# Performance work log

Hardware: AMD Instinct MI355X
Metric: run time of the kernel (lower is better)

## Reference

```python
"""Hybrid YOCO-style decoder trunk: short gated convolution layer(s) followed by forgetting-attention layer(s) that share one K/V.

Inputs:
  x            (BATCH, SEQ, D_MODEL) float32 residual-stream input
  meta         (N_META, D_MODEL) learned meta tokens prepended to every sequence
  ffn1_* / ffn2_*  stacked (DEPTH, ...) weights of the two macaron half-step SwiGLU FFNs
  ln_gain/ln_bias  (DEPTH, 3, D_MODEL) post-norm LayerNorm parameters
  conv_*       stacked (N_A, ...) short gated convolution mixer weights
  kv_w, f_bias shared key / value / forget-gate projection (computed once after the last A layer)
  attn_w_q/o   stacked (N_B, ...) per-layer query / output projections of the forgetting attention
Output: (BATCH, SEQ, D_MODEL); meta-token positions are dropped.
"""
import math
import jax, jax.numpy as jnp
from jax import lax

D_MODEL = 1024
BATCH = 2
SEQ = 8192
DEPTH = 2

N_META = 16
N_A = DEPTH // 2
N_B = DEPTH - N_A
N_HEADS = 8
HEAD_DIM = D_MODEL // N_HEADS
D_FF = 2816
CONV_WIDTH = 3
BLOCK = 128
PAD = (-N_META) % BLOCK
LN_EPS = 1e-5
DEEPNORM_ALPHA = (2 * DEPTH) ** 0.25
DEEPNORM_BETA = (8 * DEPTH) ** -0.25
NEG_INF = -1e30


def layer_norm(x, g, b):
    xf = x.astype(jnp.float32)
    mu = jnp.mean(xf, axis=-1, keepdims=True)
    var = jnp.mean(jnp.square(xf - mu), axis=-1, keepdims=True)
    y = (xf - mu) * lax.rsqrt(var + LN_EPS) * g.astype(jnp.float32) + b.astype(jnp.float32)
    return y.astype(x.dtype)


def swiglu(x, wg, wu, wd):
    return (jax.nn.silu(x @ wg) * (x @ wu)) @ wd


def short_conv(x, w_in, w_conv, w_out):
    bgate, cgate, val = jnp.split(x @ w_in, 3, axis=-1)
    u = cgate * val
    y = lax.conv_general_dilated(
        u, w_conv[:, None, :].astype(u.dtype),
        window_strides=(1,), padding=[(CONV_WIDTH - 1, 0)],
        dimension_numbers=("NWC", "WIO", "NWC"),
        feature_group_count=D_MODEL)
    return (bgate * y) @ w_out


def shared_kv(h, kv_w, f_bias):
    bsz, L, _ = h.shape
    kvf = h @ kv_w
    k = kvf[..., :D_MODEL].reshape(bsz, L, N_HEADS, HEAD_DIM)
    v = kvf[..., D_MODEL:2 * D_MODEL].reshape(bsz, L, N_HEADS, HEAD_DIM)
    f_logit = (kvf[..., 2 * D_MODEL:] + f_bias).astype(jnp.float32)
    log_f = jax.nn.log_sigmoid(f_logit)
    pad4 = ((0, 0), (PAD, 0), (0, 0), (0, 0))
    k = jnp.pad(k, pad4).transpose(0, 2, 1, 3)
    v = jnp.pad(v, pad4).transpose(0, 2, 1, 3)
    log_f = jnp.pad(log_f, ((0, 0), (PAD, 0), (0, 0)))
    c = jnp.cumsum(log_f, axis=1).transpose(0, 2, 1)
    return k, v, c


def forgetting_attention(h, w_q, w_o, k, v, c):
    bsz, L, _ = h.shape
    Lp = L + PAD
    n_blocks = Lp // BLOCK
    scale = 1.0 / math.sqrt(HEAD_DIM)
    q = (h @ w_q).reshape(bsz, L, N_HEADS, HEAD_DIM)
    q = jnp.pad(q, ((0, 0), (PAD, 0), (0, 0), (0, 0))).transpose(0, 2, 1, 3)
    k_pos = jnp.arange(Lp)

    def one_block(i):
        start = i * BLOCK
        qb = lax.dynamic_slice_in_dim(q, start, BLOCK, axis=2)
        cq = lax.dynamic_slice_in_dim(c, start, BLOCK, axis=2)
        s = jnp.einsum("bhqd,bhkd->bhqk", qb, k).astype(jnp.float32) * scale
        s = s + cq[..., :, None] - c[..., None, :]
        q_pos = start + jnp.arange(BLOCK)
        mask = (k_pos[None, :] <= q_pos[:, None]) & (k_pos[None, :] >= PAD)
        s = jnp.where(mask, s, NEG_INF)
        p = jax.nn.softmax(s, axis=-1)
        return jnp.einsum("bhqk,bhkd->bhqd", p.astype(v.dtype), v)

    o = lax.map(one_block, jnp.arange(n_blocks))
    o = o.transpose(1, 0, 3, 2, 4).reshape(bsz, Lp, D_MODEL)[:, PAD:]
    return o @ w_o


def setup_inputs(seed: int = 0) -> dict:
    key = jax.random.key(seed)
    ks = jax.random.split(key, 20)
    f32 = jnp.float32

    def nrm(k, shape, scale):
        return jax.random.normal(k, shape, f32) * scale

    d_s = D_MODEL ** -0.5
    f_s = D_FF ** -0.5
    x = nrm(ks[0], (BATCH, SEQ, D_MODEL), 1.0)
    meta = nrm(ks[1], (N_META, D_MODEL), 1.0)
    ffn1_wg = nrm(ks[2], (DEPTH, D_MODEL, D_FF), d_s)
    ffn1_wu = nrm(ks[3], (DEPTH, D_MODEL, D_FF), d_s)
    ffn1_wd = nrm(ks[4], (DEPTH, D_FF, D_MODEL), f_s * DEEPNORM_BETA)
    ffn2_wg = nrm(ks[5], (DEPTH, D_MODEL, D_FF), d_s)
    ffn2_wu = nrm(ks[6], (DEPTH, D_MODEL, D_FF), d_s)
    ffn2_wd = nrm(ks[7], (DEPTH, D_FF, D_MODEL), f_s * DEEPNORM_BETA)
    ln_gain = 1.0 + nrm(ks[8], (DEPTH, 3, D_MODEL), 0.02)
    ln_bias = nrm(ks[9], (DEPTH, 3, D_MODEL), 0.02)
    conv_w_in = nrm(ks[10], (N_A, D_MODEL, 3 * D_MODEL), d_s)
    conv_w = nrm(ks[11], (N_A, CONV_WIDTH, D_MODEL), CONV_WIDTH ** -0.5)
    conv_w_out = nrm(ks[12], (N_A, D_MODEL, D_MODEL), d_s * DEEPNORM_BETA)
    w_k = nrm(ks[13], (D_MODEL, D_MODEL), d_s)
    w_v = nrm(ks[14], (D_MODEL, D_MODEL), d_s * DEEPNORM_BETA)
    w_f = nrm(ks[15], (D_MODEL, N_HEADS), d_s * 0.5)
    kv_w = jnp.concatenate([w_k, w_v, w_f], axis=1)
    f_bias = 3.0 + nrm(ks[16], (N_HEADS,), 0.5)
    attn_w_q = nrm(ks[17], (N_B, D_MODEL, D_MODEL), d_s)
    attn_w_o = nrm(ks[18], (N_B, D_MODEL, D_MODEL), d_s * DEEPNORM_BETA)
    return {"x": x, "meta": meta,
            "ffn1_wg": ffn1_wg, "ffn1_wu": ffn1_wu, "ffn1_wd": ffn1_wd,
            "ffn2_wg": ffn2_wg, "ffn2_wu": ffn2_wu, "ffn2_wd": ffn2_wd,
            "ln_gain": ln_gain, "ln_bias": ln_bias,
            "conv_w_in": conv_w_in, "conv_w": conv_w, "conv_w_out": conv_w_out,
            "kv_w": kv_w, "f_bias": f_bias,
            "attn_w_q": attn_w_q, "attn_w_o": attn_w_o}


def reference(x, meta, ffn1_wg, ffn1_wu, ffn1_wd, ffn2_wg, ffn2_wu, ffn2_wd,
              ln_gain, ln_bias, conv_w_in, conv_w, conv_w_out, kv_w, f_bias,
              attn_w_q, attn_w_o):
    bsz = x.shape[0]
    h = jnp.concatenate(
        [jnp.broadcast_to(meta.astype(x.dtype)[None], (bsz, N_META, D_MODEL)), x], axis=1)
    k_sh = v_sh = c_sh = None
    for l in range(DEPTH):
        h = layer_norm(DEEPNORM_ALPHA * h + 0.5 * swiglu(h, ffn1_wg[l], ffn1_wu[l], ffn1_wd[l]),
                       ln_gain[l, 0], ln_bias[l, 0])
        if l < N_A:
            mix = short_conv(h, conv_w_in[l], conv_w[l], conv_w_out[l])
        else:
            j = l - N_A
            mix = forgetting_attention(h, attn_w_q[j], attn_w_o[j], k_sh, v_sh, c_sh)
        h = layer_norm(DEEPNORM_ALPHA * h + mix, ln_gain[l, 1], ln_bias[l, 1])
        h = layer_norm(DEEPNORM_ALPHA * h + 0.5 * swiglu(h, ffn2_wg[l], ffn2_wu[l], ffn2_wd[l]),
                       ln_gain[l, 2], ln_bias[l, 2])
        if l == N_A - 1:
            k_sh, v_sh, c_sh = shared_kv(h, kv_w, f_bias)
    return h[:, N_META:]
```

## Files before the change

kernel.hip:

```cpp
#include <hip/hip_runtime.h>
#include <hip/hip_bf16.h>
#include <hip/hip_cooperative_groups.h>
#include <cstdio>
#include <cstdint>
namespace cg = cooperative_groups;

namespace pg8 {
#define PG8_LAS __attribute__((address_space(3)))
typedef unsigned short bf16_t;
typedef short bf16x8 __attribute__((ext_vector_type(8)));
typedef float f32x4 __attribute__((ext_vector_type(4)));
typedef unsigned u32x4 __attribute__((ext_vector_type(4)));
constexpr int BM = 256, BK = 64, HALF = 128, HTB = HALF * BK * 2  , STAGE_BYTES = 8 * HTB, NXCD = 8, WGM = 8;

__host__ __device__ __forceinline__ int lds_byte(int r, int c) { const int st = (r >> 4) * 2 + (c >> 5), rr = r & 15, cc = c & 31, ob = rr * 64 + cc * 2; return st * 1024 + (ob ^ (((ob >> 9) & 1) << 5)); }
__host__ __device__ __forceinline__ void stage_rc(int b, int& R, int& C) { const int st = b / 1024, sb = b % 1024, swz = sb ^ (((sb >> 9) & 1) << 5); R = (st >> 1) * 16 + swz / 64; C = (st & 1) * 32 + (swz % 64) / 2; }
__host__ __device__ __forceinline__ int perm32(int rho) { const int n = rho >> 4, i = rho & 15; return 8 * (i >> 2) + 4 * n + (i & 3); }

struct Unit { int pm, pn; };
struct Gemm { const bf16_t* A; const bf16_t* Bt; int M, N, K; };

struct StaticOrder {
    int nM, nN, nwg, G, c;
    __host__ __device__ void init(int M, int N, int G_, int c_) { nM = M / BM; nN = N / BM; nwg = nM * nN; G = G_; c = c_; }
// ... 309 lines not shown
        asm volatile("s_waitcnt lgkmcnt(0)" ::: "memory"); SBAR();                 \
        o[d0] = __builtin_amdgcn_mfma_f32_32x32x16_bf16(pa0, (bf16x8){l0[0], l0[1], l0[2], l0[3], h0[0], h0[1], h0[2], h0[3]}, o[d0], 0, 0, 0);   \
        o[d0] = __builtin_amdgcn_mfma_f32_32x32x16_bf16(pa1, (bf16x8){l1[0], l1[1], l1[2], l1[3], h1[0], h1[1], h1[2], h1[3]}, o[d0], 0, 0, 0);   \
        o[d0] = __builtin_amdgcn_mfma_f32_32x32x16_bf16(pa2, (bf16x8){l2[0], l2[1], l2[2], l2[3], h2[0], h2[1], h2[2], h2[3]}, o[d0], 0, 0, 0);   \
        o[d0] = __builtin_amdgcn_mfma_f32_32x32x16_bf16(pa3, (bf16x8){l3[0], l3[1], l3[2], l3[3], h3[0], h3[1], h3[2], h3[3]}, o[d0], 0, 0, 0); } while (0)
    PV_D0(0); PV_D0(1); PV_D0(2); PV_D0(3);
#undef PV_D0
#undef TRRD
}

template <class TIn, class TOut> struct BlockRef { const TIn* Q; const TIn* K; const TIn* V; TOut* O; const float* CB; int P0; };
template <class TIn> struct Seam {
    bf16x8 qr[8];
    bf16x8 st_v0, st_v1, st_k0, st_k1; f32x4 sf0, sf1, sf2, sf3;
    f32x4 tq[16];
};
__device__ __forceinline__ int swa_jlo(int P0, int W) { const int lowk = P0 - W + 1; return lowk > 0 ? lowk / KVBLK : 0; }
#define ROW(p, k0, rr) ((p) + (size_t)((k0) + (rr)) * D + sc)
#define VMW() asm volatile("s_waitcnt vmcnt(0)" ::: "memory")
#define VMWN(n) asm volatile("s_waitcnt vmcnt(%0)" :: "i"(n) : "memory")
#define SLOAD_H(Kp, Vp, k0) do { S.st_v0 = load8<TIn>(ROW(Vp, k0, sr)); S.st_v1 = load8<TIn>(ROW(Vp, k0, 32 + sr));              \
                         S.st_k0 = load8<TIn>(ROW(Kp, k0, sr)); S.st_k1 = load8<TIn>(ROW(Kp, k0, 32 + sr)); } while (0)
#define SWRITE_HK(bf) do { *(bf16x8*)(K_lds + (bf) * SHM_K + kws) = S.st_k0; *(bf16x8*)(K_lds + (bf) * SHM_K + kws + 32 * 256) = S.st_k1; } while (0)
#define SWRITE_HV(bf) do { *(bf16x8*)(V_lds + (bf) * SHM_V + vst0) = S.st_v0; *(bf16x8*)(V_lds + (bf) * SHM_V + vst1) = S.st_v1; } while (0)
#define SWRITE_H(bf) do { SWRITE_HV(bf); SWRITE_HK(bf); } while (0)
#define SLOAD_F(p, k0) do { S.sf0 = *(const f32x4*)ROW(p, k0, sr); S.sf1 = *(const f32x4*)(ROW(p, k0, sr) + 4);                \
                            S.sf2 = *(const f32x4*)ROW(p, k0, 32 + sr); S.sf3 = *(const f32x4*)(ROW(p, k0, 32 + sr) + 4); } while (0)
#define SWRITE_KF(bf) do { *(bf16x8*)(K_lds + (bf) * SHM_K + kws) = pack8(S.sf0, S.sf1); *(bf16x8*)(K_lds + (bf) * SHM_K + kws + 32 * 256) = pack8(S.sf2, S.sf3); } while (0)
#define SWRITE_VF(bf) do { *(bf16x8*)(V_lds + (bf) * SHM_V + vst0) = pack8(S.sf0, S.sf1); *(bf16x8*)(V_lds + (bf) * SHM_V + vst1) = pack8(S.sf2, S.sf3); } while (0)
template <class TIn, class TOut>
__device__ __forceinline__ void causal_swa_prime(const BlockRef<TIn, TOut>& cur, int W, char* lds, Seam<TIn>& S) {
    constexpr bool F32 = same_t<TIn, float>::v;
    int tid_ = threadIdx.x; asm volatile("" : "+v"(tid_));
    const int tid = tid_, wid = __builtin_amdgcn_readfirstlane(tid >> 6), lane = tid & 63, r32 = lane & 31, hi = lane >> 5;
    const int sr = tid >> 4, sc = (tid & 15) * 8, kws = KSWZ(sr, sc * 2); char* K_lds = lds + 2 * SHM_V;
    const int kb0 = swa_jlo(cur.P0, W) * KVBLK;
    for (int d0 = 0; d0 < 8; ++d0) S.qr[d0] = load8<TIn>(cur.Q + (size_t)(wid * QBLK + r32) * D + d0 * 16 + hi * 8);
    if constexpr (F32) { SLOAD_F((const float*)cur.K, kb0); VMW(); SWRITE_KF(0); SBAR(); SLOAD_F((const float*)cur.V, kb0); }
    else { SLOAD_H(cur.K, cur.V, kb0); VMW(); SWRITE_HK(0); }
    __syncthreads();
}
template <class TIn, class TOut>
__device__ __forceinline__ void causal_swa_block(const BlockRef<TIn, TOut>& cur, const BlockRef<TIn, TOut>& nxt, int skv, int W, char* lds, Seam<TIn>& S) {
    constexpr bool F32 = same_t<TIn, float>::v;
    int tid_ = threadIdx.x; asm volatile("" : "+v"(tid_));
    const int tid = tid_, wid = __builtin_amdgcn_readfirstlane(tid >> 6), lane = tid & 63, r32 = lane & 31, hi = lane >> 5;
    const int j_lo = swa_jlo(cur.P0, W);
    int j_hi = (cur.P0 + QB - 1) / KVBLK + 1; if (j_hi > skv / KVBLK) j_hi = skv / KVBLK;
    const int NT = j_hi - j_lo;
    const int kbn = swa_jlo(nxt.P0, W) * KVBLK;
    const int qlo = cur.P0 + wid * QBLK, qm = qlo + r32 - 4 * hi;
    char* V_lds = lds; char* K_lds = lds + 2 * SHM_V;
    float* ws = (float*)(lds + 2 * SHM_V + 2 * SHM_K) + wid * 64; float* li_l = ws, * al_l = ws + 32;
    float m_reg = -1e30f, l_reg = 0; f32x16 o[4] = {};
    const ALAS float* cbl = (const ALAS float*)(lds + 2 * SHM_V + 2 * SHM_K + NW * 64 * 4);
    { const int nk4 = j_hi * (KVBLK / 4); for (int i = tid; i < nk4; i += 64 * NW) ((ALAS f32x4*)cbl)[i] = ((const f32x4*)cur.CB)[i]; __syncthreads(); }
    const int sr = tid >> 4, sc = (tid & 15) * 8, vst0 = v_st(sr, sc), vst1 = v_st(32 + sr, sc), kws = KSWZ(sr, sc * 2);
    const int vb0 = (int)(uintptr_t)V_lds + v_rd_base(lane);
    const TIn* Kh = cur.K; const TIn* Vh = cur.V;
#define RESC(a) do { if (__any((a) < 1.f)) { if (hi == 0) al_l[r32] = (a); asm volatile("s_waitcnt lgkmcnt(0)" ::: "memory");              \
                     for (int d_ = 0; d_ < 4; ++d_) for (int r = 0; r < 16; ++r) o[d_][r] *= al_l[crow(r, hi)]; } } while (0)
#define KBASE(t) ((j_lo + (t)) * KVBLK)
#define CBT(t) (cbl + KBASE(t) + 4 * hi)
#define ACT(t) (KBASE(t) <= qlo + QBLK - 1 && KBASE(t) + KVBLK - 1 >= qlo - W + 1)
#define MASKT(P0_, P1_, t) do { const int kb_ = KBASE(t); if ((!SK || ACT(t)) && (kb_ + KVBLK - 1 > qlo || kb_ <= qlo + QBLK - 1 - W)) mask_tile(P0_, P1_, qm - kb_, (unsigned)W); } while (0)
    constexpr int NQL = F32 ? 16 : 8;
    constexpr bool SK = WSKIP && !F32;
#define SEAM_K0() do { VMWN(NQL); if constexpr (F32) { SWRITE_KF(0); SBAR(); SLOAD_F((const float*)nxt.V, kbn); } else { SWRITE_HK(0); } SBAR(); } while (0)
    f32x16 pA0, pA1, pB0, pB1; float mnA, mnB, alA, alB; bf16x8 pa0, pa1, pa2, pa3;
    if constexpr (F32) { VMW(); SWRITE_VF(0); SBAR(); } else { SWRITE_HV(0); SBAR(); }
    if (NT > 1) { if constexpr (F32) SLOAD_F((const float*)Kh, KBASE(1)); else SLOAD_H(Kh, Vh, KBASE(1)); }
    SBAR(); qkt<0, SK>(pA0, pA1, K_lds, r32, hi, S.qr, ACT(0), CBT(0));
    if constexpr (F32) { if (NT > 1) { VMW(); SWRITE_KF(1); SBAR(); SLOAD_F((const float*)Vh, KBASE(1)); } }
    MASKT(pA0, pA1, 0); partialSM(pA0, pA1, m_reg, mnA, alA);
    if (NT > 1) { VMW(); if constexpr (F32) { SWRITE_VF(1); SBAR(); if (NT > 2) SLOAD_F((const float*)Kh, KBASE(2)); } else SWRITE_H(1); }
    __syncthreads();
#define HALF_STEP(PX0, PX1, mnX, alX, PY0, PY1, alY, t, KB, VB, SB) do {                                                      \
        SBAR(); qkt<KB, SK>(PX0, PX1, K_lds, r32, hi, S.qr, ACT(t), CBT(t));                                             \
        finishSM(PY0, PY1, alY, l_reg, pa0, pa1, pa2, pa3); SBAR();                                                           \
        if ((t) + 1 < NT) { if constexpr (F32) { VMW(); SWRITE_KF(SB); SBAR(); SLOAD_F((const float*)Vh, KBASE((t) + 1)); }  \
                            else { SLOAD_H(Kh, Vh, KBASE((t) + 1)); } SBAR(); }                                               \
        pv_tile<VB, SK>(o, vb0, pa0, pa1, pa2, pa3, ACT((t) - 1)); MASKT(PX0, PX1, (t)); partialSM(PX0, PX1, m_reg, mnX, alX);                                        \
        __syncthreads();                                                                                                      \
        if ((t) + 1 < NT) { VMW(); if constexpr (F32) { SWRITE_VF(SB); SBAR(); if ((t) + 2 < NT) SLOAD_F((const float*)Kh, KBASE((t) + 2)); } \
                            else { SWRITE_H(SB); } }                                                                          \
        RESC(alX); __syncthreads(); } while (0)
    for (int t = 1; t + 1 < NT; t += 2) {
        HALF_STEP(pB0, pB1, mnB, alB, pA0, pA1, alA, t, 1, 0, 0);
        HALF_STEP(pA0, pA1, mnA, alA, pB0, pB1, alB, t + 1, 0, 1, 1);
    }
    const bool even = (NT & 1) == 0;
    if (even) { SBAR(); qkt<1, SK>(pB0, pB1, K_lds, r32, hi, S.qr, ACT(NT - 1), CBT(NT - 1)); SBAR(); }
#define QROW(e) (nxt.Q + (size_t)(wid * QBLK + r32) * D + ((e) >> 1) * 16 + hi * 8 + ((e) & 1) * 4)
    if constexpr (F32) { SLOAD_F((const float*)nxt.K, kbn); SBAR();
#pragma unroll
        for (int e = 0; e < 8; ++e) S.tq[e] = *(const f32x4*)QROW(e); }
    else { SLOAD_H(nxt.K, nxt.V, kbn); SBAR();
#pragma unroll
        for (int d0 = 0; d0 < 8; ++d0) S.qr[d0] = load8<TIn>(nxt.Q + (size_t)(wid * QBLK + r32) * D + d0 * 16 + hi * 8); }
    SBAR();
    finishSM(pA0, pA1, alA, l_reg, pa0, pa1, pa2, pa3); SBAR();
    if constexpr (F32) {
#pragma unroll
        for (int e = 8; e < 16; ++e) S.tq[e] = *(const f32x4*)QROW(e); SBAR(); }
#undef QROW
    pv_tile<0, SK>(o, vb0, pa0, pa1, pa2, pa3, ACT(even ? NT - 2 : NT - 1));
    if (even) { MASKT(pB0, pB1, NT - 1); partialSM(pB0, pB1, m_reg, mnB, alB); __syncthreads(); RESC(alB);
        finishSM(pB0, pB1, alB, l_reg, pa0, pa1, pa2, pa3); SBAR(); pv_tile<1, SK>(o, vb0, pa0, pa1, pa2, pa3, ACT(NT - 1)); }
    SBAR(); SEAM_K0();
    if (hi == 0) li_l[r32] = l_reg; asm volatile("s_waitcnt lgkmcnt(0)" ::: "memory");
    float rli[16];
#pragma unroll
    for (int r = 0; r < 16; ++r) rli[r] = __builtin_amdgcn_rcpf(li_l[crow(r, hi)]);
    TOut* Ow = cur.O + (size_t)(wid * QBLK) * OSTR;
#pragma unroll
    for (int r = 0; r < 16; ++r) { const int orow = crow(r, hi);
#pragma unroll
        for (int d0 = 0; d0 < 4; ++d0) { const float v = o[d0][r] * rli[r];
            if constexpr (same_t<TOut, float>::v) { Ow[(size_t)orow * OSTR + d0 * 32 + r32] = v; }
            else { const float vn = __shfl_xor(v, 1);
                   if ((r32 & 1) == 0) *(unsigned*)(Ow + (size_t)orow * OSTR + d0 * 32 + r32) = cvtpk(v, vn); } } }
    if constexpr (F32) {
#pragma unroll
        for (int d0 = 0; d0 < 8; ++d0) S.qr[d0] = pack8(S.tq[2 * d0], S.tq[2 * d0 + 1]); }
    __syncthreads();
#undef RESC
#undef KBASE
#undef CBT
#undef ACT
#undef MASKT
#undef SEAM_K0
#undef HALF_STEP
}
#undef ROW
#undef VMW
#undef VMWN
#undef SLOAD_H
#undef SWRITE_HK
#undef SWRITE_HV
#undef SWRITE_H
#undef SLOAD_F
#undef SWRITE_KF
#undef SWRITE_VF

#undef KSWZ
#undef SBAR
}

#define LAS __attribute__((address_space(3)))
typedef unsigned short bf16;
typedef float f32x4 __attribute__((ext_vector_type(4)));
typedef unsigned u32x4 __attribute__((ext_vector_type(4)));
typedef unsigned u32x2 __attribute__((ext_vector_type(2)));
constexpr int NWAVES = 8, NTHR = 512;
constexpr int DM = 1024, FF = 2816, TOK = 16384, MT = 16640, NMETA = 16, SEQ = 8192, NH = 8, KVPOS = 8256;
constexpr float LN_EPS = 1e-5f;
constexpr size_t MiB = 1u << 20;
constexpr size_t UPSZ = (size_t)2 * FF * DM, DNSZ = (size_t)DM * FF, SQ = (size_t)DM * DM;
constexpr size_t W_UP10 = 0, W_DN10 = W_UP10 + UPSZ, W_UP20 = W_DN10 + DNSZ, W_DN20 = W_UP20 + UPSZ, W_CIN = W_DN20 + DNSZ, W_COUT = W_CIN + 3 * SQ, W_KV = W_COUT + SQ,
                 W_UP11 = W_KV + 2 * SQ, W_DN11 = W_UP11 + UPSZ, W_UP21 = W_DN11 + DNSZ, W_DN21 = W_UP21 + UPSZ, W_Q = W_DN21 + DNSZ, W_O = W_Q + SQ, W_END = W_O + SQ;
constexpr size_t WS_W = 1 * MiB, WS_HB = 84 * MiB, WS_BIG = 117 * MiB, WS_V = 207 * MiB, WS_XM = 240 * MiB, WS_FLOG = 241 * MiB, WS_CB = 242 * MiB, WS_END = 243 * MiB;
static_assert(WS_W + W_END * 2 <= WS_HB && WS_HB + (size_t)MT * DM * 2 <= WS_BIG && WS_BIG + (size_t)MT * FF * 2 <= WS_V && WS_V + (size_t)2 * NH * KVPOS * 128 * 2 <= WS_XM, "ws map");
static_assert((size_t)2 * NH * KVPOS * 128 * 2 <= W_CIN * 2, "K overlay fits in the dead layer-0 FFN weights");
static_assert((size_t)(MT + NMETA) * NH * 4 <= MiB && (size_t)2 * NH * KVPOS * 4 <= MiB && (size_t)256 * DM * 4 <= MiB, "small buffers");
constexpr int LDS_PHASE = 131072, LDS_TOTAL = LDS_PHASE + 256;
static_assert(att::LDS_BYTES <= LDS_PHASE && pg8::STAGE_BYTES <= LDS_PHASE, "LDS");

struct Args { const float* in[17]; float* out; unsigned char* ws; };

__device__ __forceinline__ unsigned pk2(float lo, float hi) { return pg8::cvt_pk_bf16(lo, hi); }
__device__ __forceinline__ float wave_sum(float v) {
#pragma unroll
    for (int o = 1; o < 64; o <<= 1) v += __shfl_xor(v, o);
    return v;
}
__device__ __forceinline__ void tr_item(const float* W, int ldw, int K, int k0, int n0, bf16* WTrow0, LAS float* scr, int lane) {
#pragma unroll 8
    for (int i = 0; i < 32; ++i) { const int kk = 2 * i + (lane >> 5); scr[kk * 33 + (lane & 31)] = W[(size_t)(k0 + kk) * ldw + n0 + (lane & 31)]; }
    asm volatile("s_waitcnt lgkmcnt(0)" ::: "memory");
    const int c = lane & 7;
#pragma unroll
    for (int j = 0; j < 4; ++j) { const int n = (lane >> 3) + 8 * j; const LAS float* s = scr + (8 * c) * 33 + n;
        u32x4 o; o.x = pk2(s[0 * 33], s[1 * 33]); o.y = pk2(s[2 * 33], s[3 * 33]); o.z = pk2(s[4 * 33], s[5 * 33]); o.w = pk2(s[6 * 33], s[7 * 33]);
        *(u32x4*)(WTrow0 + (size_t)n * K + k0 + 8 * c) = o; }
    asm volatile("s_waitcnt lgkmcnt(0)" ::: "memory");
}
__device__ __forceinline__ int drow(int kind, int n0) {
    if (kind == 0) return n0;
    if (kind == 1) return (n0 >> 7) * 256 + (n0 & 127);
    if (kind == 2) return (n0 >> 7) * 256 + 128 + (n0 & 127);
    if (n0 < 1024) return 2048 + n0;
    if (n0 < 2048) { const int j = n0 - 1024; return (j >> 7) * 256 + (j & 127); }
    { const int j = n0 - 2048; return (j >> 7) * 256 + 128 + (j & 127); }
}
#define TR_TRY(Wp, ldw_, K_, N_, dst_, kind_) { const int cnt_ = ((K_) / 64) * ((N_) / 32); if (r < cnt_) { const int nblk_ = (N_) / 32, kb_ = r / nblk_, n0_ = (r % nblk_) * 32; \
        tr_item((Wp), (ldw_), (K_), kb_ * 64, n0_, (dst_) + (size_t)drow((kind_), n0_) * (K_), scr, lane); continue; } r -= cnt_; }
__device__ __forceinline__ void p0_prologue(const Args& a, LAS unsigned char* lds, int vcu, int G) {
    int tid_ = threadIdx.x; asm volatile("" : "+v"(tid_)); const int lane = tid_ & 63, wave = __builtin_amdgcn_readfirstlane(tid_ >> 6); (void)lane; (void)wave;
    const int gw = vcu * NWAVES + wave, NGW = G * NWAVES, gtid = blockIdx.x * NTHR + tid_, NGT = G * NTHR;
    bf16* WT = (bf16*)(a.ws + WS_W);
    LAS float* scr = (LAS float*)(lds + wave * 16384);
    constexpr int I_UP = (DM / 64) * (FF / 32), I_DN = (FF / 64) * (DM / 32), I_SQ = (DM / 64) * (DM / 32);
    constexpr int NITEMS = 8 * I_UP + 4 * I_DN + 3 * I_SQ + 2 * I_SQ + 3 * I_SQ;
    for (int it = gw; it < NITEMS; it += NGW) {
        int r = it;
        TR_TRY(a.in[2], FF, DM, FF, WT + W_UP10, 1) TR_TRY(a.in[3], FF, DM, FF, WT + W_UP10, 2) TR_TRY(a.in[4], DM, FF, DM, WT + W_DN10, 0)
        TR_TRY(a.in[5], FF, DM, FF, WT + W_UP20, 1) TR_TRY(a.in[6], FF, DM, FF, WT + W_UP20, 2) TR_TRY(a.in[7], DM, FF, DM, WT + W_DN20, 0)
        TR_TRY(a.in[10], 3 * DM, DM, 3 * DM, WT + W_CIN, 3) TR_TRY(a.in[12], DM, DM, DM, WT + W_COUT, 0) TR_TRY(a.in[13], 2 * DM + NH, DM, 2 * DM, WT + W_KV, 0)
        TR_TRY(a.in[2] + (size_t)DM * FF, FF, DM, FF, WT + W_UP11, 1) TR_TRY(a.in[3] + (size_t)DM * FF, FF, DM, FF, WT + W_UP11, 2) TR_TRY(a.in[4] + (size_t)DM * FF, DM, FF, DM, WT + W_DN11, 0)
        TR_TRY(a.in[5] + (size_t)DM * FF, FF, DM, FF, WT + W_UP21, 1) TR_TRY(a.in[6] + (size_t)DM * FF, FF, DM, FF, WT + W_UP21, 2) TR_TRY(a.in[7] + (size_t)DM * FF, DM, FF, DM, WT + W_DN21, 0)
        TR_TRY(a.in[15], DM, DM, DM, WT + W_Q, 0) TR_TRY(a.in[16], DM, DM, DM, WT + W_O, 0)
    }
    bf16* hb = (bf16*)(a.ws + WS_HB); const float* x = a.in[0];
    for (int idx = gtid; idx < TOK * 128; idx += NGT) { const f32x4 v0 = *(const f32x4*)(x + (size_t)idx * 8), v1 = *(const f32x4*)(x + (size_t)idx * 8 + 4);
        *(u32x4*)(hb + (size_t)idx * 8) = pg8::pack8(v0, v1); }
    float* Xm = (float*)(a.ws + WS_XM); const float* meta = a.in[1];
    for (int idx = gtid; idx < 256 * 128; idx += NGT) { const int row = idx >> 7; f32x4 v0 = {0.f, 0.f, 0.f, 0.f}, v1 = v0;
        if (row < NMETA) { v0 = *(const f32x4*)(meta + (size_t)idx * 8); v1 = *(const f32x4*)(meta + (size_t)idx * 8 + 4); }
        *(f32x4*)(Xm + (size_t)idx * 8) = v0; *(f32x4*)(Xm + (size_t)idx * 8 + 4) = v1; *(u32x4*)(hb + (size_t)TOK * DM + (size_t)idx * 8) = pg8::pack8(v0, v1); }
    bf16* Vb = (bf16*)(a.ws + WS_V);
    for (int idx = gtid; idx < 16 * 48 * 16; idx += NGT) { const int bh = idx / (48 * 16), rem = idx % (48 * 16);
        *(u32x4*)(Vb + ((size_t)bh * KVPOS + 8208) * 128 + (size_t)rem * 8) = (u32x4){0u, 0u, 0u, 0u}; }
}
template <bool HB, bool FLOG>
__device__ __forceinline__ void ln_phase(const Args& a, LAS unsigned char* lds, int nrows, const float* gain, const float* beta, int vcu, int G) {
    int tid_ = threadIdx.x; asm volatile("" : "+v"(tid_)); const int lane = tid_ & 63, wave = __builtin_amdgcn_readfirstlane(tid_ >> 6); (void)lane; (void)wave;
    const int gw = vcu * NWAVES + wave, NGW = G * NWAVES;
    float* Xt = a.out; float* Xm = (float*)(a.ws + WS_XM); bf16* hb = (bf16*)(a.ws + WS_HB); float* flog = (float*)(a.ws + WS_FLOG);
    LAS float* wfl = (LAS float*)lds;
    if (FLOG) { const float* kvw = a.in[13];
        for (int k = tid_; k < DM; k += NTHR) { const f32x4 w0 = *(const f32x4*)(kvw + (size_t)k * (2 * DM + NH) + 2 * DM), w1 = *(const f32x4*)(kvw + (size_t)k * (2 * DM + NH) + 2 * DM + 4);
            wfl[0 * DM + k] = w0[0]; wfl[1 * DM + k] = w0[1]; wfl[2 * DM + k] = w0[2]; wfl[3 * DM + k] = w0[3]; wfl[4 * DM + k] = w1[0]; wfl[5 * DM + k] = w1[1]; wfl[6 * DM + k] = w1[2]; wfl[7 * DM + k] = w1[3]; }
        __syncthreads(); }
    f32x4 g[4], bt[4];
#pragma unroll
    for (int j = 0; j < 4; ++j) { g[j] = *(const f32x4*)(gain + 4 * lane + 256 * j); bt[j] = *(const f32x4*)(beta + 4 * lane + 256 * j); }
    for (int row = gw; row < nrows; row += NGW) {
        float* xr = (row < TOK) ? Xt + (size_t)row * DM : Xm + (size_t)(row - TOK) * DM;
        f32x4 v[4]; float s = 0.f;
#pragma unroll
        for (int j = 0; j < 4; ++j) { v[j] = *(const f32x4*)(xr + 4 * lane + 256 * j); s += (v[j][0] + v[j][1]) + (v[j][2] + v[j][3]); }
        const float mean = wave_sum(s) * (1.f / DM); float s2 = 0.f;
#pragma unroll
        for (int j = 0; j < 4; ++j) { v[j] = v[j] - mean; s2 += (v[j][0] * v[j][0] + v[j][1] * v[j][1]) + (v[j][2] * v[j][2] + v[j][3] * v[j][3]); }
        const float rstd = 1.f / sqrtf(wave_sum(s2) * (1.f / DM) + LN_EPS);
#pragma unroll
        for (int j = 0; j < 4; ++j) { v[j] = v[j] * rstd * g[j] + bt[j]; *(f32x4*)(xr + 4 * lane + 256 * j) = v[j];
            if (HB) { u32x2 w; w.x = pk2(v[j][0], v[j][1]); w.y = pk2(v[j][2], v[j][3]); *(u32x2*)(hb + (size_t)row * DM + 4 * lane + 256 * j) = w; } }
        if (FLOG) { float myv = 0.f;
#pragma unroll
            for (int h = 0; h < NH; ++h) { float d = 0.f;
#pragma unroll
                for (int j = 0; j < 4; ++j) { const f32x4 w = *(const LAS f32x4*)(wfl + h * DM + 4 * lane + 256 * j); d += (v[j][0] * w[0] + v[j][1] * w[1]) + (v[j][2] * w[2] + v[j][3] * w[3]); }
                d = wave_sum(d); if (lane == h) myv = d; }
            if (lane < NH) { const float z = myv + a.in[14][lane]; const float ls = fminf(z, 0.f) - log1pf(expf(-fabsf(z))); flog[(size_t)row * NH + lane] = ls; } }
    }
    if (FLOG) __syncthreads();
}
__device__ __forceinline__ f32x4 bflo(u32x4 w, int half) { const unsigned a = half ? w.z : w.x, b = half ? w.w : w.y;
    return (f32x4){__uint_as_float(a << 16), __uint_as_float(a & 0xffff0000u), __uint_as_float(b << 16), __uint_as_float(b & 0xffff0000u)}; }
__device__ __forceinline__ void conv_phase(const Args& a, int G) {
    int tid_ = threadIdx.x; asm volatile("" : "+v"(tid_)); const int lane = tid_ & 63, wave = __builtin_amdgcn_readfirstlane(tid_ >> 6); (void)lane; (void)wave;
    const int gtid = blockIdx.x * NTHR + tid_, NGT = G * NTHR;
    bf16* ub = (bf16*)(a.ws + WS_BIG); bf16* bb = ub + (size_t)MT * DM; const float* cw = a.in[11];
    constexpr int NGRP = TOK / 8 + 2;
    for (int item = gtid; item < NGRP * 128; item += NGT) { const int ch = item & 127, rg = item >> 7;
        int b, p0; if (rg < TOK / 8) { b = rg >> 10; p0 = 16 + (rg & 1023) * 8; } else { b = 0; p0 = (rg - TOK / 8) * 8; }
        const f32x4 w0a = *(const f32x4*)(cw + ch * 8), w0b = *(const f32x4*)(cw + ch * 8 + 4), w1a = *(const f32x4*)(cw + DM + ch * 8), w1b = *(const f32x4*)(cw + DM + ch * 8 + 4),
                    w2a = *(const f32x4*)(cw + 2 * DM + ch * 8), w2b = *(const f32x4*)(cw + 2 * DM + ch * 8 + 4);
        u32x4 um2 = {0u, 0u, 0u, 0u}, um1 = um2;
#define UROW(p) ((p) < 16 ? (size_t)(TOK + (p)) : (size_t)(b * SEQ + (p) - 16))
        if (p0 - 2 >= 0) um2 = *(const u32x4*)(ub + UROW(p0 - 2) * DM + ch * 8);
        if (p0 - 1 >= 0) um1 = *(const u32x4*)(ub + UROW(p0 - 1) * DM + ch * 8);
#pragma unroll
        for (int i = 0; i < 8; ++i) { const size_t ro = UROW(p0 + i) * DM + ch * 8;
            const u32x4 u0 = *(const u32x4*)(ub + ro), bg = *(const u32x4*)(bb + ro);
            const f32x4 ya = w0a * bflo(um2, 0) + w1a * bflo(um1, 0) + w2a * bflo(u0, 0), yb = w0b * bflo(um2, 1) + w1b * bflo(um1, 1) + w2b * bflo(u0, 1);
            *(u32x4*)(bb + ro) = pg8::pack8(bflo(bg, 0) * ya, bflo(bg, 1) * yb);
            um2 = um1; um1 = u0; }
#undef UROW
    }
}
__device__ __forceinline__ void scan_bh(const Args& a, LAS unsigned char* lds, int bh) {
    const float* flog = (const float*)(a.ws + WS_FLOG); float* cb = (float*)(a.ws + WS_CB) + (size_t)bh * KVPOS;
    int tid_ = threadIdx.x; asm volatile("" : "+v"(tid_));
    const int b = bh >> 3, h = bh & 7, tid = tid_, lane = tid & 63, wave = tid >> 6; LAS float* wtot = (LAS float*)lds;
    constexpr int PER = 17; float v[PER]; float s = 0.f;
#pragma unroll
    for (int i = 0; i < PER; ++i) { const int p = tid * PER + i; float x = 0.f;
        if (p < SEQ + NMETA) { const size_t row = p < 16 ? (size_t)(TOK + p) : (size_t)(b * SEQ + p - 16); x = flog[row * NH + h]; }
        s += x; v[i] = s; }
    float incl = s;
#pragma unroll
    for (int o = 1; o < 64; o <<= 1) { const float t = __shfl_up(incl, o); if (lane >= o) incl += t; }
    if (lane == 63) wtot[wave] = incl;
    __syncthreads();
    float base = incl - s;
    for (int w = 0; w < wave; ++w) base += wtot[w];
    const float NS = -11.313708498984761f;
#pragma unroll
    for (int i = 0; i < PER; ++i) { const int p = tid * PER + i; if (p < KVPOS) cb[p] = (p < SEQ + NMETA) ? NS * (base + v[i]) : 0.f; }
    __syncthreads();
}
#define XB_TMO      128
#define XB_XCNT(j)  (256  + 64 * (j))
#define XB_XSUB(j)  (1280 + 64 * (j))
#define XB_XGEN(j)  (2304 + 64 * (j))
#define XB_TOP      3328
#define XB_TOPGEN   3392
#define XCD_BAR_WORDS 3456
#define XB_SPIN_CAP (1u << 18)

__device__ __forceinline__ unsigned xb_ld(unsigned* p)              { return __hip_atomic_load(p, __ATOMIC_RELAXED, __HIP_MEMORY_SCOPE_AGENT); }
__device__ __forceinline__ unsigned xb_add(unsigned* p, unsigned v) { return __hip_atomic_fetch_add(p, v, __ATOMIC_RELAXED, __HIP_MEMORY_SCOPE_AGENT); }
__device__ __forceinline__ unsigned xb_xcc_id() { return (unsigned)__builtin_amdgcn_s_getreg((3 << 11) | 20) & 0xFu; }
#define XB_SPIN(cond, bar) do { unsigned _sp = 0; while (cond) { __builtin_amdgcn_s_sleep(1); \
    if ((++_sp & 255u) == 0u) { if (xb_ld(&(bar)[XB_TMO])) break; if (_sp > XB_SPIN_CAP) { atomicAdd(&(bar)[XB_TMO], 1u); break; } } } } while (0)

struct XcdBarrier {
    unsigned* bar; unsigned x;
    volatile LAS unsigned* st;
};

__device__ __forceinline__ XcdBarrier xcd_barrier_post(unsigned* bar, volatile LAS unsigned* st) {
    XcdBarrier b; b.bar = bar; b.x = xb_xcc_id(); b.st = st;
    if (threadIdx.x == 0) (void)xb_add(&bar[XB_XCNT(b.x)], 1u);
    return b;
}
__device__ __forceinline__ void xcd_barrier_complete(unsigned* bar, unsigned x, unsigned& nloc, unsigned& nx) {
    const unsigned G = gridDim.x * gridDim.y * gridDim.z;
    unsigned sum, cnt, mine, sp = 0u;
    for (;;) {
        sum = 0u; cnt = 0u; mine = 0u;
#pragma unroll
        for (unsigned j = 0; j < 16; ++j) { const unsigned c = xb_ld(&bar[XB_XCNT(j)]); sum += c; cnt += (c > 0u) ? 1u : 0u; mine = (j == x) ? c : mine; }
        if (sum == G) break;
        __builtin_amdgcn_s_sleep(1);
        if ((++sp & 255u) == 0u) { if (xb_ld(&bar[XB_TMO])) break; if (sp > XB_SPIN_CAP) { atomicAdd(&bar[XB_TMO], 1u); break; } }
    }
    nloc = mine > 0u ? mine : 1u; nx = cnt > 0u ? cnt : 1u;
}

__device__ __forceinline__ void xcd_barrier(const XcdBarrier& b) {
    asm volatile("s_waitcnt vmcnt(0)" ::: "memory");
    __syncthreads();
    if (threadIdx.x == 0) {
        unsigned* bar = b.bar;
        __builtin_amdgcn_s_waitcnt(0);
        unsigned nloc = b.st[0], nx = b.st[1];
        if (nloc == 0u) { xcd_barrier_complete(bar, b.x, nloc, nx); b.st[0] = nloc; b.st[1] = nx; }
        const unsigned old = xb_add(&bar[XB_XSUB(b.x)], 1u);
        const unsigned gen = old / nloc;
        if (old + 1u == (gen + 1u) * nloc) {
            __builtin_amdgcn_fence(__ATOMIC_RELEASE, "agent");
            asm volatile("s_waitcnt vmcnt(0)" ::: "memory");
            const unsigned og = xb_add(&bar[XB_TOP], 1u);
            const unsigned tg = og / nx;
            if (og + 1u == (tg + 1u) * nx) xb_add(&bar[XB_TOPGEN], 1u);
            else XB_SPIN(xb_ld(&bar[XB_TOPGEN]) == tg, bar);
            __builtin_amdgcn_fence(__ATOMIC_ACQUIRE, "agent");
            xb_add(&bar[XB_XGEN(b.x)], 1u);
            asm volatile("s_waitcnt vmcnt(0)" ::: "memory");
        } else {
            XB_SPIN(xb_ld(&bar[XB_XGEN(b.x)]) == gen, bar);
            __builtin_amdgcn_fence(__ATOMIC_ACQUIRE, "agent");
            asm volatile("s_waitcnt vmcnt(0)" ::: "memory");
        }
    }
    __syncthreads();
}

typedef att::BlockRef<att::bf16, att::bf16> ABlock;
__device__ __forceinline__ ABlock att_ref(const Args& a, int L, int pass) {
    const int bh = L >> 4, x = L & 15, qb = pass ? 31 - x : x, b = bh >> 3, h = bh & 7;
    const att::bf16* Q = (const att::bf16*)(a.ws + WS_BIG); att::bf16* O = (att::bf16*)(a.ws + WS_BIG + 32 * MiB);
    const att::bf16* K = (const att::bf16*)(a.ws + WS_W); const att::bf16* V = (const att::bf16*)(a.ws + WS_V);
    ABlock r; r.Q = Q + ((size_t)bh * SEQ + (size_t)qb * 256) * 128; r.K = K + (size_t)bh * KVPOS * 128; r.V = V + (size_t)bh * KVPOS * 128;
    r.O = O + ((size_t)b * SEQ + (size_t)qb * 256) * DM + h * 128; r.CB = (const float*)(a.ws + WS_CB) + (size_t)bh * KVPOS; r.P0 = NMETA + qb * 256;
    return r;
}
__device__ __forceinline__ void attn_phase(const Args& a, char* lds, int vcu, int G) {
    constexpr int total = 256, W = 1 << 30;
    int L = vcu; if (L >= total) return;
    int pass = 0; ABlock cur = att_ref(a, L, 0);
    att::Seam<att::bf16> S;
    att::causal_swa_prime<att::bf16, att::bf16>(cur, W, lds, S);
    for (;;) {
        const bool more_pass = pass == 0, more_item = L + G < total, last = !more_pass && !more_item;
        int passn = pass + 1, Ln = L;
        if (!more_pass) { passn = 0; Ln = more_item ? L + G : L; }
        const ABlock nxt = last ? cur : att_ref(a, Ln, passn);
        att::causal_swa_block<att::bf16, att::bf16>(cur, nxt, KVPOS, W, lds, S);
        if (last) break;
        cur = nxt; pass = passn; L = Ln;
    }
}

__global__ void __launch_bounds__(NTHR, 2) yoco_fwd(Args a) {
    extern __shared__ __attribute__((aligned(16))) unsigned char lds_raw[];
    cg::grid_group grid = cg::this_grid();
    LAS unsigned char* lds = (LAS unsigned char*)lds_raw;
    if (threadIdx.x < 64) ((LAS unsigned*)(lds + LDS_PHASE))[threadIdx.x] = 0u;
    __syncthreads();
    XcdBarrier bar = xcd_barrier_post((unsigned*)a.ws, (volatile LAS unsigned*)(lds + LDS_PHASE));
    const int G = gridDim.x, bx = blockIdx.x, vcu = (G % 8 == 0) ? (bx % 8) * (G / 8) + bx / 8 : bx;
    bf16* WT = (bf16*)(a.ws + WS_W); bf16* hb = (bf16*)(a.ws + WS_HB); bf16* big = (bf16*)(a.ws + WS_BIG);
    float* Xm = (float*)(a.ws + WS_XM);
    const float* lng = a.in[8]; const float* lnb = a.in[9];
#define GEMM(EpiT, E_, A_, B_, M_, N_, K_) do { pg8::Gemm g_{(A_), (B_), (M_), (N_), (K_)}; pg8::StaticOrder S_; S_.init((M_), (N_), G, bx); \
        pg8::gemm_phase<EpiT, pg8::StaticOrder, true, true>(lds, g_, S_, (E_)); } while (0)

    p0_prologue(a, lds, vcu, G);
    grid.sync();
    { pg8::EpiSwiglu E{big, FF}; GEMM(pg8::EpiSwiglu, E, hb, WT + W_UP10, MT, 2 * FF, DM); }
    xcd_barrier(bar);
    { pg8::EpiResid E{a.in[0], a.out, Xm, Xm, 0.5f}; GEMM(pg8::EpiResid, E, big, WT + W_DN10, MT, DM, FF); }
    xcd_barrier(bar);
    ln_phase<true, false>(a, lds, TOK + NMETA, lng + 0 * DM, lnb + 0 * DM, vcu, G);
    xcd_barrier(bar);
    { pg8::EpiConvIn E{big, big + (size_t)MT * DM}; GEMM(pg8::EpiConvIn, E, hb, WT + W_CIN, MT, 3 * DM, DM); }
    xcd_barrier(bar);
    conv_phase(a, G);
    xcd_barrier(bar);
    { pg8::EpiResid E{a.out, a.out, Xm, Xm, 1.0f}; GEMM(pg8::EpiResid, E, big + (size_t)MT * DM, WT + W_COUT, MT, DM, DM); }
    xcd_barrier(bar);
    ln_phase<true, false>(a, lds, TOK + NMETA, lng + 1 * DM, lnb + 1 * DM, vcu, G);
    xcd_barrier(bar);
    { pg8::EpiSwiglu E{big, FF}; GEMM(pg8::EpiSwiglu, E, hb, WT + W_UP20, MT, 2 * FF, DM); }
    xcd_barrier(bar);
    { pg8::EpiResid E{a.out, a.out, Xm, Xm, 0.5f}; GEMM(pg8::EpiResid, E, big, WT + W_DN20, MT, DM, FF); }
    xcd_barrier(bar);
    ln_phase<true, true>(a, lds, TOK + NMETA, lng + 2 * DM, lnb + 2 * DM, vcu, G);
    xcd_barrier(bar);
    { pg8::EpiKV E{WT  , (bf16*)(a.ws + WS_V)}; GEMM(pg8::EpiKV, E, hb, WT + W_KV, MT, 2 * DM, DM); }
    { pg8::EpiSwiglu E{big, FF}; GEMM(pg8::EpiSwiglu, E, hb, WT + W_UP11, TOK, 2 * FF, DM); }
    for (int bh = G - 1 - bx; bh < 2 * NH; bh += G) scan_bh(a, lds, bh);
    xcd_barrier(bar);
    { pg8::EpiResid E{a.out, a.out, Xm, Xm, 0.5f}; GEMM(pg8::EpiResid, E, big, WT + W_DN11, TOK, DM, FF); }
    xcd_barrier(bar);
    ln_phase<true, false>(a, lds, TOK, lng + 3 * DM, lnb + 3 * DM, vcu, G);
    xcd_barrier(bar);
    { pg8::EpiQ E{big}; GEMM(pg8::EpiQ, E, hb, WT + W_Q, TOK, DM, DM); }
    xcd_barrier(bar);
    attn_phase(a, (char*)lds_raw, vcu, G);
    xcd_barrier(bar);
    { pg8::EpiResid E{a.out, a.out, Xm, Xm, 1.0f}; GEMM(pg8::EpiResid, E, big + (size_t)16 * MiB  , WT + W_O, TOK, DM, DM); }
    xcd_barrier(bar);
    ln_phase<true, false>(a, lds, TOK, lng + 4 * DM, lnb + 4 * DM, vcu, G);
    xcd_barrier(bar);
    { pg8::EpiSwiglu E{big, FF}; GEMM(pg8::EpiSwiglu, E, hb, WT + W_UP21, TOK, 2 * FF, DM); }
    xcd_barrier(bar);
    { pg8::EpiResid E{a.out, a.out, Xm, Xm, 0.5f}; GEMM(pg8::EpiResid, E, big, WT + W_DN21, TOK, DM, FF); }
    xcd_barrier(bar);
    ln_phase<false, false>(a, lds, TOK, lng + 5 * DM, lnb + 5 * DM, vcu, G);
#undef GEMM
}

extern "C" void kernel_launch(void* const* d_in, const int* in_sizes, int n_in, void* d_out, int out_size, void* d_ws, size_t ws_size, hipStream_t stream) {
    static int grid = 0;
    if (grid == 0) {
        if (n_in != 17 || in_sizes[0] != TOK * DM || out_size != TOK * DM || ws_size < WS_END) {
            fprintf(stderr, "kernel_launch: unexpected shapes (n_in %d, in0 %d, out %d, ws %zu); nothing launched\n", n_in, n_in > 0 ? in_sizes[0] : -1, out_size, ws_size); grid = -1; return; }
        int dev = 0, cus = 0, per_cu = 0;
        (void)hipGetDevice(&dev); (void)hipDeviceGetAttribute(&cus, hipDeviceAttributeMultiprocessorCount, dev);
        if (hipFuncSetAttribute((const void*)yoco_fwd, hipFuncAttributeMaxDynamicSharedMemorySize, LDS_TOTAL) != hipSuccess) { fprintf(stderr, "kernel_launch: hipFuncSetAttribute failed\n"); grid = -1; return; }
        if (hipOccupancyMaxActiveBlocksPerMultiprocessor(&per_cu, (const void*)yoco_fwd, NTHR, LDS_TOTAL) != hipSuccess || per_cu < 1) { fprintf(stderr, "kernel_launch: occupancy query says %d blocks/CU\n", per_cu); grid = -1; return; }
        grid = cus;
    }
    if (grid < 0) return;
    if (hipMemsetAsync(d_ws, 0, 65536, stream) != hipSuccess) { fprintf(stderr, "kernel_launch: memset failed\n"); return; }
    Args a{};
    for (int i = 0; i < 17; ++i) a.in[i] = (const float*)d_in[i];
    a.out = (float*)d_out; a.ws = (unsigned char*)d_ws;
    void* args[] = {&a};
    hipError_t e = hipLaunchCooperativeKernel((const void*)yoco_fwd, dim3(grid), dim3(NTHR), args, LDS_TOTAL, stream);
    if (e != hipSuccess) fprintf(stderr, "kernel_launch: cooperative launch failed: %s (grid %d)\n", hipGetErrorString(e), grid);
}
```

Before: 2.127 ms.

## Compute shared meta-token rows once with a dedicated small-M MFMA phase

The meta tokens are identical across the batch, so their rows previously rode along in every GEMM as an extra partial tile (MT = TOK + padded meta rows). This adds a meta_phase that computes the 16 meta rows once with split-K 16x16 MFMA over eight waves, reduces them through LDS, and writes them with the same epilogue semantics, while the main GEMMs now run with M = TOK only. The intent is to drop a ragged M-tile from each layer-0 GEMM. The cost is a slow, latency-bound phase per GEMM, and the KV epilogue must duplicate the meta rows for both batches.

```diff
diff --git a/kernel.hip b/kernel.hip
--- a/kernel.hip
+++ b/kernel.hip
@@ -635,6 +635,46 @@
     for (int i = 0; i < PER; ++i) { const int p = tid * PER + i; if (p < KVPOS) cb[p] = (p < SEQ + NMETA) ? NS * (base + v[i]) : 0.f; }
     __syncthreads();
 }
+typedef short bf16x8_t __attribute__((ext_vector_type(8)));
+enum { MK_SWIGLU = 0, MK_RESID = 1, MK_CONVIN = 2, MK_KV = 3 };
+template <int KIND>
+__device__ __forceinline__ void meta_phase(const Args& a, LAS unsigned char* lds, const bf16* A, int K, const bf16* Wt, int nunits, float scale, int G) {
+    int tid_ = threadIdx.x; asm volatile("" : "+v"(tid_)); const int lane = tid_ & 63, wave = __builtin_amdgcn_readfirstlane(tid_ >> 6);
+    const int m = lane & 15, kq = lane >> 4, kper = K / 8, k0 = wave * kper;
+    LAS f32x4* red = (LAS f32x4*)lds;
+    for (int u = G - 1 - (int)blockIdx.x; u < nunits; u += G) {
+        constexpr bool DUAL_ALWAYS = (KIND == MK_SWIGLU);
+        const bool dual = DUAL_ALWAYS || (KIND == MK_CONVIN && u < 64);
+        int r0;
+        if (KIND == MK_SWIGLU) { const int j0 = 16 * u; r0 = (j0 >> 7) * 256 + (j0 & 127); }
+        else if (KIND == MK_CONVIN) { if (u < 64) { const int j0 = 16 * u; r0 = (j0 >> 7) * 256 + (j0 & 127); } else r0 = 2048 + 16 * (u - 64); }
+        else r0 = 16 * u;
+        const bf16* ap = A + (size_t)m * K + k0 + 8 * kq; const bf16* b0p = Wt + (size_t)(r0 + m) * K + k0 + 8 * kq; const bf16* b1p = b0p + (size_t)128 * K;
+        f32x4 acc0 = {0.f, 0.f, 0.f, 0.f}, acc1 = acc0;
+#pragma unroll 4
+        for (int k = 0; k < kper; k += 32) { const bf16x8_t av = *(const bf16x8_t*)(ap + k), b0 = *(const bf16x8_t*)(b0p + k);
+            acc0 = __builtin_amdgcn_mfma_f32_16x16x32_bf16(b0, av, acc0, 0, 0, 0);
+            if (dual) { const bf16x8_t b1 = *(const bf16x8_t*)(b1p + k); acc1 = __builtin_amdgcn_mfma_f32_16x16x32_bf16(b1, av, acc1, 0, 0, 0); } }
+        red[(wave * 2 + 0) * 64 + lane] = acc0; red[(wave * 2 + 1) * 64 + lane] = acc1;
+        __syncthreads();
+        if (wave == 0) {
+            acc0 = red[lane]; acc1 = red[64 + lane];
+#pragma unroll
+            for (int w = 1; w < 8; ++w) { acc0 += red[(w * 2) * 64 + lane]; acc1 += red[(w * 2 + 1) * 64 + lane]; }
+            const int fq = kq;
+            if (KIND == MK_SWIGLU) { const f32x4 v = pg8::silu_mul4(acc0, acc1); u32x2 w; w.x = pk2(v[0], v[1]); w.y = pk2(v[2], v[3]);
+                *(u32x2*)((bf16*)(a.ws + WS_BIG) + (size_t)(TOK + m) * FF + 16 * u + 4 * fq) = w; }
+            else if (KIND == MK_RESID) { float* xp = (float*)(a.ws + WS_XM) + (size_t)m * DM + 16 * u + 4 * fq; const f32x4 x = *(const f32x4*)xp; *(f32x4*)xp = x * 1.4142135623730951f + acc0 * scale; }
+            else if (KIND == MK_CONVIN) { bf16* ub = (bf16*)(a.ws + WS_BIG); bf16* bb = ub + (size_t)MT * DM;
+                if (u < 64) { const f32x4 v = acc0 * acc1; u32x2 w; w.x = pk2(v[0], v[1]); w.y = pk2(v[2], v[3]); *(u32x2*)(ub + (size_t)(TOK + m) * DM + 16 * u + 4 * fq) = w; }
+                else { u32x2 w; w.x = pk2(acc0[0], acc0[1]); w.y = pk2(acc0[2], acc0[3]); *(u32x2*)(bb + (size_t)(TOK + m) * DM + 16 * (u - 64) + 4 * fq) = w; } }
+            else { const int n0 = 16 * u, col = n0 & 1023, h = col >> 7, d = (col & 127) + 4 * fq; bf16* base = (n0 < 1024) ? (bf16*)(a.ws + WS_W) : (bf16*)(a.ws + WS_V);
+                u32x2 w; w.x = pk2(acc0[0], acc0[1]); w.y = pk2(acc0[2], acc0[3]);
+                *(u32x2*)(base + ((size_t)(0 * NH + h) * KVPOS + m) * 128 + d) = w; *(u32x2*)(base + ((size_t)(1 * NH + h) * KVPOS + m) * 128 + d) = w; }
+        }
+        __syncthreads();
+    }
+}
 #define XB_TMO      128
 #define XB_XCNT(j)  (256  + 64 * (j))
 #define XB_XSUB(j)  (1280 + 64 * (j))
@@ -745,27 +785,34 @@
 
     p0_prologue(a, lds, vcu, G);
     grid.sync();
-    { pg8::EpiSwiglu E{big, FF}; GEMM(pg8::EpiSwiglu, E, hb, WT + W_UP10, MT, 2 * FF, DM); }
-    xcd_barrier(bar);
-    { pg8::EpiResid E{a.in[0], a.out, Xm, Xm, 0.5f}; GEMM(pg8::EpiResid, E, big, WT + W_DN10, MT, DM, FF); }
+    meta_phase<MK_SWIGLU>(a, lds, hb + (size_t)TOK * DM, DM, WT + W_UP10, FF / 16, 0.f, G);
+    { pg8::EpiSwiglu E{big, FF}; GEMM(pg8::EpiSwiglu, E, hb, WT + W_UP10, TOK, 2 * FF, DM); }
+    xcd_barrier(bar);
+    meta_phase<MK_RESID>(a, lds, big + (size_t)TOK * FF, FF, WT + W_DN10, DM / 16, 0.5f, G);
+    { pg8::EpiResid E{a.in[0], a.out, Xm, Xm, 0.5f}; GEMM(pg8::EpiResid, E, big, WT + W_DN10, TOK, DM, FF); }
     xcd_barrier(bar);
     ln_phase<true, false>(a, lds, TOK + NMETA, lng + 0 * DM, lnb + 0 * DM, vcu, G);
     xcd_barrier(bar);
-    { pg8::EpiConvIn E{big, big + (size_t)MT * DM}; GEMM(pg8::EpiConvIn, E, hb, WT + W_CIN, MT, 3 * DM, DM); }
+    meta_phase<MK_CONVIN>(a, lds, hb + (size_t)TOK * DM, DM, WT + W_CIN, 128, 0.f, G);
+    { pg8::EpiConvIn E{big, big + (size_t)MT * DM}; GEMM(pg8::EpiConvIn, E, hb, WT + W_CIN, TOK, 3 * DM, DM); }
     xcd_barrier(bar);
     conv_phase(a, G);
     xcd_barrier(bar);
-    { pg8::EpiResid E{a.out, a.out, Xm, Xm, 1.0f}; GEMM(pg8::EpiResid, E, big + (size_t)MT * DM, WT + W_COUT, MT, DM, DM); }
+    meta_phase<MK_RESID>(a, lds, big + (size_t)MT * DM + (size_t)TOK * DM, DM, WT + W_COUT, DM / 16, 1.0f, G);
+    { pg8::EpiResid E{a.out, a.out, Xm, Xm, 1.0f}; GEMM(pg8::EpiResid, E, big + (size_t)MT * DM, WT + W_COUT, TOK, DM, DM); }
     xcd_barrier(bar);
     ln_phase<true, false>(a, lds, TOK + NMETA, lng + 1 * DM, lnb + 1 * DM, vcu, G);
     xcd_barrier(bar);
-    { pg8::EpiSwiglu E{big, FF}; GEMM(pg8::EpiSwiglu, E, hb, WT + W_UP20, MT, 2 * FF, DM); }
-    xcd_barrier(bar);
-    { pg8::EpiResid E{a.out, a.out, Xm, Xm, 0.5f}; GEMM(pg8::EpiResid, E, big, WT + W_DN20, MT, DM, FF); }
+    meta_phase<MK_SWIGLU>(a, lds, hb + (size_t)TOK * DM, DM, WT + W_UP20, FF / 16, 0.f, G);
+    { pg8::EpiSwiglu E{big, FF}; GEMM(pg8::EpiSwiglu, E, hb, WT + W_UP20, TOK, 2 * FF, DM); }
+    xcd_barrier(bar);
+    meta_phase<MK_RESID>(a, lds, big + (size_t)TOK * FF, FF, WT + W_DN20, DM / 16, 0.5f, G);
+    { pg8::EpiResid E{a.out, a.out, Xm, Xm, 0.5f}; GEMM(pg8::EpiResid, E, big, WT + W_DN20, TOK, DM, FF); }
     xcd_barrier(bar);
     ln_phase<true, true>(a, lds, TOK + NMETA, lng + 2 * DM, lnb + 2 * DM, vcu, G);
     xcd_barrier(bar);
-    { pg8::EpiKV E{WT  , (bf16*)(a.ws + WS_V)}; GEMM(pg8::EpiKV, E, hb, WT + W_KV, MT, 2 * DM, DM); }
+    meta_phase<MK_KV>(a, lds, hb + (size_t)TOK * DM, DM, WT + W_KV, 2 * DM / 16, 0.f, G);
+    { pg8::EpiKV E{WT  , (bf16*)(a.ws + WS_V)}; GEMM(pg8::EpiKV, E, hb, WT + W_KV, TOK, 2 * DM, DM); }
     { pg8::EpiSwiglu E{big, FF}; GEMM(pg8::EpiSwiglu, E, hb, WT + W_UP11, TOK, 2 * FF, DM); }
     for (int bh = G - 1 - bx; bh < 2 * NH; bh += G) scan_bh(a, lds, bh);
     xcd_barrier(bar);
```

Result: faster. 2.007 ms (-5.7%).
